# Optimization experiments

Hardware: AMD Instinct MI355X
Metric: run time of the kernel (lower is better)

## Reference

```python
"""Two layers of a hybrid decoder trunk with parallel head groups (Hymba-style).

Inputs:
  x         (BATCH, SEQ, D_MODEL)  residual stream
  p         (DEPTH, BATCH, SEQ, PLE_DIM) per-layer input embeddings
  positions (BATCH, SEQ) int32 token positions (used for rotary angles)
  plus per-layer weights stacked along a leading DEPTH axis.
Output: (BATCH, SEQ, D_MODEL).

Per layer (sandwich RMSNorm around every sub-layer):
  h += 1/2 * post(SwiGLU_a(pre(h)))
  h +=       post(W_out [ norm(MLA heads) ; norm(dilated-window heads) ])
  h += 1/2 * post(SwiGLU_b(pre(h)))
  h +=       post((p[i] W_ple) * sigmoid(pre(h) W_gate))
"""
import jax, jax.numpy as jnp
from jax import lax

D_MODEL = 1024
BATCH = 4
SEQ = 8192
DEPTH = 2

PLE_DIM = 256
D_MIX = D_MODEL
MLA_HEADS = 8
MLA_NOPE = 64
MLA_ROPE = 32
MLA_V = 64
Q_LORA = 256
KV_LORA = 128
DIL_HEADS = 8
DIL_HEAD_DIM = 64
DIL_CONFIGS = ((128, 1), (512, 4), (2048, 16))
D_FF = 2816
MACARON = 0.5
ROPE_THETA = 10000.0
EPS = 1e-6
Q_BLOCK = 128
NEG = -1e30
N_NORMS = 8

MLA_WIDTH = MLA_HEADS * MLA_V
DIL_WIDTH = DIL_HEADS * DIL_HEAD_DIM
N_IN = Q_LORA + KV_LORA + MLA_ROPE + 3 * DIL_WIDTH


def rmsnorm(x, g):
    xf = x.astype(jnp.float32)
    y = xf * lax.rsqrt(jnp.mean(xf * xf, axis=-1, keepdims=True) + EPS)
    return (y * g.astype(jnp.float32)).astype(x.dtype)


def rope_tables(positions, dim, dtype):
    inv = ROPE_THETA ** (-jnp.arange(0, dim, 2, dtype=jnp.float32) / dim)
    ang = positions.astype(jnp.float32)[..., None] * inv
    return jnp.cos(ang)[:, :, None, :].astype(dtype), jnp.sin(ang)[:, :, None, :].astype(dtype)


def apply_rope(x, cos, sin):
    x1, x2 = jnp.split(x, 2, axis=-1)
    return jnp.concatenate([x1 * cos - x2 * sin, x2 * cos + x1 * sin], axis=-1)


def swiglu(x, w_gate, w_up, w_down):
    return (jax.nn.silu(x @ w_gate) * (x @ w_up)) @ w_down


def mla_attention(q_nope, q_rope, k_nope, k_rope, v):
    """Causal MLA attention swept over 128-query blocks.
    q_nope (B,S,H,NOPE), q_rope (B,S,H,ROPE), k_nope (B,S,H,NOPE), k_rope (B,S,ROPE), v (B,S,H,V)."""
    B, S, H, _ = q_nope.shape
    nb = S // Q_BLOCK
    scale = (MLA_NOPE + MLA_ROPE) ** -0.5
    key_pos = jnp.arange(S)

    def block(n):
        start = n * Q_BLOCK
        qn = lax.dynamic_slice_in_dim(q_nope, start, Q_BLOCK, axis=1)
        qr = lax.dynamic_slice_in_dim(q_rope, start, Q_BLOCK, axis=1)
        s = (jnp.einsum('bqhd,bkhd->bhqk', qn, k_nope)
             + jnp.einsum('bqhd,bkd->bhqk', qr, k_rope)).astype(jnp.float32) * scale
        q_pos = start + jnp.arange(Q_BLOCK)
        causal = key_pos[None, :] <= q_pos[:, None]
        s = jnp.where(causal[None, None], s, NEG)
        w = jax.nn.softmax(s, axis=-1).astype(v.dtype)
        return jnp.einsum('bhqk,bkhd->bqhd', w, v)

    out = lax.map(block, jnp.arange(nb))
    return out.transpose(1, 0, 2, 3, 4).reshape(B, S, H * v.shape[-1])


def dilated_branch(q, k, v, window, dilation):
    """Causal dilated sliding window: query t attends to t, t-d, ..., t-window.
    Keys are gathered by stride: each residue class mod d becomes a contiguous
    subsequence on which a banded window of window//d (+self) is applied.
    Returns output (B,S,H,dh) and log softmax denominator (B,S,H) in float32."""
    B, S, H, dh = q.shape
    L = S // dilation
    w_sub = window // dilation
    nb = -(-L // Q_BLOCK)
    Lp = nb * Q_BLOCK

    def to_sub(t):
        t = t.reshape(B, L, dilation, H, dh).transpose(0, 2, 1, 3, 4).reshape(B * dilation, L, H, dh)
        t = jnp.pad(t, ((0, 0), (0, Lp - L), (0, 0), (0, 0)))
        return t.reshape(B * dilation, nb, Q_BLOCK, H, dh)

    def with_prev(t):
        prev = jnp.pad(t, ((0, 0), (1, 0), (0, 0), (0, 0), (0, 0)))[:, :-1]
        return jnp.concatenate([prev, t], axis=2)

    qs, ks, vs = to_sub(q), to_sub(k), to_sub(v)
    kk, vv = with_prev(ks), with_prev(vs)
    s = jnp.einsum('gnqhd,gnkhd->gnhqk', qs, kk).astype(jnp.float32) * (dh ** -0.5)
    qi = jnp.arange(Q_BLOCK)[:, None]
    ki = jnp.arange(2 * Q_BLOCK)[None, :]
    dist = qi + Q_BLOCK - ki
    key_sub = jnp.arange(nb)[:, None, None] * Q_BLOCK + ki[None] - Q_BLOCK
    valid = (dist >= 0)[None] & (dist <= w_sub)[None] & (key_sub >= 0)
    s = jnp.where(valid[None, :, None], s, NEG)
    m = jnp.max(s, axis=-1, keepdims=True)
    e = jnp.exp(s - m)
    den = jnp.sum(e, axis=-1, keepdims=True)
    lse = (m + jnp.log(den))[..., 0]
    o = jnp.einsum('gnhqk,gnkhd->gnqhd', (e / den).astype(v.dtype), vv)
    o = (o.reshape(B * dilation, Lp, H, dh)[:, :L]
         .reshape(B, dilation, L, H, dh).transpose(0, 2, 1, 3, 4).reshape(B, S, H, dh))
    lse = (lse.transpose(0, 1, 3, 2).reshape(B * dilation, Lp, H)[:, :L]
           .reshape(B, dilation, L, H).transpose(0, 2, 1, 3).reshape(B, S, H))
    return o, lse


def dilated_attention(q, k, v):
    outs, lses = [], []
    for window, dilation in DIL_CONFIGS:
        o, l = dilated_branch(q, k, v, window, dilation)
        outs.append(o)
        lses.append(l)
    wts = jax.nn.softmax(jnp.stack(lses, axis=0), axis=0).astype(q.dtype)
    return jnp.einsum('kbsh,kbshd->bshd', wts, jnp.stack(outs, axis=0))


def hybrid_mixer(h, cos_m, sin_m, cos_d, sin_d, w_in, q_norm, w_q_up, kv_norm, w_kv_up, grp_gain, w_out):
    B, S, _ = h.shape
    z = h @ w_in
    c0 = Q_LORA
    c1 = c0 + KV_LORA
    c2 = c1 + MLA_ROPE
    q_lat, kv_lat, k_rope, qkv_d = jnp.split(z, [c0, c1, c2], axis=-1)
    q = (rmsnorm(q_lat, q_norm) @ w_q_up).reshape(B, S, MLA_HEADS, MLA_NOPE + MLA_ROPE)
    q_nope = q[..., :MLA_NOPE]
    q_rope = apply_rope(q[..., MLA_NOPE:], cos_m, sin_m)
    kv = (rmsnorm(kv_lat, kv_norm) @ w_kv_up).reshape(B, S, MLA_HEADS, MLA_NOPE + MLA_V)
    k_nope, v_mla = kv[..., :MLA_NOPE], kv[..., MLA_NOPE:]
    k_rope = apply_rope(k_rope[:, :, None, :], cos_m, sin_m)[:, :, 0]
    o_mla = mla_attention(q_nope, q_rope, k_nope, k_rope, v_mla)
    qd, kd, vd = [t.reshape(B, S, DIL_HEADS, DIL_HEAD_DIM) for t in jnp.split(qkv_d, 3, axis=-1)]
    qd = apply_rope(qd, cos_d, sin_d)
    kd = apply_rope(kd, cos_d, sin_d)
    o_dil = dilated_attention(qd, kd, vd).reshape(B, S, DIL_WIDTH)
    merged = jnp.concatenate([rmsnorm(o_mla, grp_gain[:MLA_WIDTH]),
                              rmsnorm(o_dil, grp_gain[MLA_WIDTH:])], axis=-1)
    return merged @ w_out


def setup_inputs(seed: int = 0) -> dict:
    key = jax.random.key(seed)
    ks = jax.random.split(key, 16)
    f32 = jnp.float32

    def w(k, shape, fan_in):
        return jax.random.normal(k, shape, f32) * (fan_in ** -0.5)

    def gain(k, shape):
        return 1.0 + 0.02 * jax.random.normal(k, shape, f32)

    return {
        "x": jax.random.normal(ks[0], (BATCH, SEQ, D_MODEL), f32),
        "p": jax.random.normal(ks[1], (DEPTH, BATCH, SEQ, PLE_DIM), f32),
        "positions": jnp.broadcast_to(jnp.arange(SEQ, dtype=jnp.int32), (BATCH, SEQ)),
        "norm_gains": gain(ks[2], (DEPTH, N_NORMS, D_MODEL)),
        "w_in": w(ks[3], (DEPTH, D_MODEL, N_IN), D_MODEL),
        "q_norm": gain(ks[4], (DEPTH, Q_LORA)),
        "w_q_up": w(ks[5], (DEPTH, Q_LORA, MLA_HEADS * (MLA_NOPE + MLA_ROPE)), Q_LORA),
        "kv_norm": gain(ks[6], (DEPTH, KV_LORA)),
        "w_kv_up": w(ks[7], (DEPTH, KV_LORA, MLA_HEADS * (MLA_NOPE + MLA_V)), KV_LORA),
        "group_out_norm": gain(ks[8], (DEPTH, D_MIX)),
        "w_out": w(ks[9], (DEPTH, D_MIX, D_MODEL), D_MIX),
        "ffn_gate": w(ks[10], (DEPTH, 2, D_MODEL, D_FF), D_MODEL),
        "ffn_up": w(ks[11], (DEPTH, 2, D_MODEL, D_FF), D_MODEL),
        "ffn_down": w(ks[12], (DEPTH, 2, D_FF, D_MODEL), D_FF),
        "w_ple": w(ks[13], (DEPTH, PLE_DIM, D_MODEL), PLE_DIM),
        "w_ple_gate": w(ks[14], (DEPTH, D_MODEL, D_MODEL), D_MODEL),
    }


def reference(x, p, positions, norm_gains, w_in, q_norm, w_q_up, kv_norm, w_kv_up,
              group_out_norm, w_out, ffn_gate, ffn_up, ffn_down, w_ple, w_ple_gate):
    cos_m, sin_m = rope_tables(positions, MLA_ROPE, x.dtype)
    cos_d, sin_d = rope_tables(positions, DIL_HEAD_DIM, x.dtype)
    h = x
    for i in range(DEPTH):
        g = norm_gains[i]
        f = swiglu(rmsnorm(h, g[0]), ffn_gate[i, 0], ffn_up[i, 0], ffn_down[i, 0])
        h = h + MACARON * rmsnorm(f, g[1])
        mix = hybrid_mixer(rmsnorm(h, g[2]), cos_m, sin_m, cos_d, sin_d, w_in[i], q_norm[i],
                           w_q_up[i], kv_norm[i], w_kv_up[i], group_out_norm[i], w_out[i])
        h = h + rmsnorm(mix, g[3])
        f = swiglu(rmsnorm(h, g[4]), ffn_gate[i, 1], ffn_up[i, 1], ffn_down[i, 1])
        h = h + MACARON * rmsnorm(f, g[5])
        gate = jax.nn.sigmoid(rmsnorm(h, g[6]) @ w_ple_gate[i])
        h = h + rmsnorm((p[i].astype(h.dtype) @ w_ple[i]) * gate, g[7])
    return h
```

## Files before the change

### kernel.hip

```cpp
#include <hip/hip_runtime.h>
#include <hip/hip_cooperative_groups.h>
#include <cstdio>
#include <cstdint>
#include <cmath>
namespace cg = cooperative_groups;
namespace pg8 {
#define PG8_LAS __attribute__((address_space(3)))
typedef unsigned short bf16_t;
typedef short bf16x8 __attribute__((ext_vector_type(8)));
typedef float f32x4 __attribute__((ext_vector_type(4)));
typedef unsigned u32x4 __attribute__((ext_vector_type(4)));
constexpr int BM = 256, BK = 64, HALF = 128, HTB = HALF * BK * 2  , STAGE_BYTES = 8 * HTB, NXCD = 8, WGM = 8;

__host__ __device__ __forceinline__ int lds_byte(int r, int c) { const int st = (r >> 4) * 2 + (c >> 5), rr = r & 15, cc = c & 31, ob = rr * 64 + cc * 2; return st * 1024 + (ob ^ (((ob >> 9) & 1) << 5)); }
__host__ __device__ __forceinline__ void stage_rc(int b, int& R, int& C) { const int st = b / 1024, sb = b % 1024, swz = sb ^ (((sb >> 9) & 1) << 5); R = (st >> 1) * 16 + swz / 64; C = (st & 1) * 32 + (swz % 64) / 2; }
__host__ __device__ __forceinline__ int perm32(int rho) { const int n = rho >> 4, i = rho & 15; return 8 * (i >> 2) + 4 * n + (i & 3); }

struct Unit { int pm, pn; };
struct Gemm { const bf16_t* A; const bf16_t* Bt; int M, N, K; };

struct StaticOrder {
    int nM, nN, nwg, G, c;
    __host__ __device__ void init(int M, int N, int G_, int c_) { nM = M / BM; nN = N / BM; nwg = nM * nN; G = G_; c = c_; }
    __host__ __device__ bool next(int i, Unit& u) const {
// ... 298 lines not shown
                        }
                    u32x4 w; w.x = ::pk2(o[0], o[1]); w.y = ::pk2(o[2], o[3]); w.z = ::pk2(o[4], o[5]); w.w = ::pk2(o[6], o[7]);
                    *(u32x4*)(O + off) = w;
                }
    }
};
}

__device__ __forceinline__ void tr_item(const float* W, int K, int N, int k0, int n0, bf16* WT, int drow0, int ldk, int dk, LAS float* scr, int lane) {
#pragma unroll 8
    for (int i = 0; i < 32; ++i) { const int kk = 2 * i + (lane >> 5); scr[kk * 33 + (lane & 31)] = W[(size_t)(k0 + kk) * N + n0 + (lane & 31)]; }
    asm volatile("s_waitcnt lgkmcnt(0)" ::: "memory");
    const int c = lane & 7;
#pragma unroll
    for (int j = 0; j < 4; ++j) { const int n = (lane >> 3) + 8 * j; const LAS float* s = scr + (8 * c) * 33 + n;
        v4u o; o.x = pk2(s[0 * 33], s[1 * 33]); o.y = pk2(s[2 * 33], s[3 * 33]); o.z = pk2(s[4 * 33], s[5 * 33]); o.w = pk2(s[6 * 33], s[7 * 33]);
        *(v4u*)(WT + (size_t)(drow0 + n) * ldk + dk + k0 + 8 * c) = o; }
    asm volatile("s_waitcnt lgkmcnt(0)" ::: "memory");
}
__device__ __forceinline__ void tr_matrix_item(const float* W, int K, int N, bf16* WT, int mode, int item, LAS float* scr, int lane, int ldk = 0, int dk = 0) {
    const int nblk = N / 32, kb = item / nblk, nb = item % nblk, k0 = 64 * kb, n0 = 32 * nb;
    int drow0 = n0;
    if (mode != 0) drow0 = 256 * (n0 >> 7) + (n0 & 127) + (mode == 2 ? 128 : 0);
    tr_item(W, K, N, k0, n0, WT, drow0, ldk ? ldk : K, dk, scr, lane);
}
__device__ __forceinline__ void convert_weights(const Params& P, unsigned char* ws, int layer, LAS unsigned char* lds, int gw, int NGW, int wave, int lane) {
    LAS float* scr = (LAS float*)(lds + wave * 16384);
    bf16* WB = (bf16*)(ws + OFF_WB);
    const float* w_in = P.in[4] + (size_t)layer * D * NIN;
    const float* w_qup = P.in[6] + (size_t)layer * QL * 768;
    const float* w_kvup = P.in[8] + (size_t)layer * KVL * 1024;
    const float* w_out = P.in[10] + (size_t)layer * D * D;
    const float* fg = P.in[11] + (size_t)layer * 2 * D * FF;
    const float* fu = P.in[12] + (size_t)layer * 2 * D * FF;
    const float* fd = P.in[13] + (size_t)layer * 2 * FF * D;
    const float* w_ple = P.in[14] + (size_t)layer * PLE * D;
    const float* w_pg = P.in[15] + (size_t)layer * D * D;
    constexpr int I_FIN = (D / 64) * (FF / 32);
    constexpr int I_FDN = (FF / 64) * (D / 32);
    constexpr int I_IN = (D / 64) * (NIN / 32);
    constexpr int I_QUP = (QL / 64) * (768 / 32);
    constexpr int I_KVUP = (KVL / 64) * (1024 / 32);
    constexpr int I_DD = (D / 64) * (D / 32);
    constexpr int I_PLE = (PLE / 64) * (D / 32);
    constexpr int NITEMS = 4 * I_FIN + 2 * I_FDN + I_IN + I_QUP + I_KVUP + 2 * I_DD + I_PLE;
    for (int it = gw; it < NITEMS; it += NGW) {
        int r = it;
        if (r < I_FIN) { tr_matrix_item(fg, D, FF, WB + WE_FIN_A, 1, r, scr, lane); continue; } r -= I_FIN;
        if (r < I_FIN) { tr_matrix_item(fu, D, FF, WB + WE_FIN_A, 2, r, scr, lane); continue; } r -= I_FIN;
        if (r < I_FIN) { tr_matrix_item(fg + (size_t)D * FF, D, FF, WB + WE_FIN_B, 1, r, scr, lane); continue; } r -= I_FIN;
        if (r < I_FIN) { tr_matrix_item(fu + (size_t)D * FF, D, FF, WB + WE_FIN_B, 2, r, scr, lane); continue; } r -= I_FIN;
        if (r < I_FDN) { tr_matrix_item(fd, FF, D, WB + WE_FDN_A, 0, r, scr, lane); continue; } r -= I_FDN;
        if (r < I_FDN) { tr_matrix_item(fd + (size_t)FF * D, FF, D, WB + WE_FDN_B, 0, r, scr, lane); continue; } r -= I_FDN;
        if (r < I_IN) { tr_matrix_item(w_in, D, NIN, WB + WE_IN, 0, r, scr, lane); continue; } r -= I_IN;
        if (r < I_QUP) { tr_matrix_item(w_qup, QL, 768, WB + WE_QUP, 0, r, scr, lane, 384, 0); continue; } r -= I_QUP;
        if (r < I_KVUP) { tr_matrix_item(w_kvup, KVL, 1024, WB + WE_QUP + (size_t)768 * 384, 0, r, scr, lane, 384, 256); continue; } r -= I_KVUP;
        if (r < I_DD) { tr_matrix_item(w_out, D, D, WB + WE_OUT, 0, r, scr, lane); continue; } r -= I_DD;
        if (r < I_PLE) { tr_matrix_item(w_ple, PLE, D, WB + WE_PLE, 0, r, scr, lane); continue; } r -= I_PLE;
        tr_matrix_item(w_pg, D, D, WB + WE_PG, 0, r, scr, lane);
    }
    {
        v4u* qk = (v4u*)(WB + WE_QUP); unsigned z0_ = 0u; asm volatile("" : "+v"(z0_)); const v4u z = {z0_, z0_, z0_, z0_};
        const int gt = gw * 64 + lane, NTT = NGW * 64;
        for (int i = gt; i < 768 * 16; i += NTT) { const int row = i >> 4, ch = i & 15; qk[(size_t)row * 48 + 32 + ch] = z; }
        for (int i = gt; i < 1024 * 32; i += NTT) { const int row = 768 + (i >> 5), ch = i & 31; qk[(size_t)row * 48 + ch] = z; }
    }
}

__device__ __forceinline__ void rope_tables(const Params& P, unsigned char* ws, int gtid, int NT) {
    const int* pos = (const int*)P.in[2];
    float* cosM = (float*)(ws + OFF_TAB); float* sinM = cosM + (size_t)T * 16; float* cosD = sinM + (size_t)T * 16; float* sinD = cosD + (size_t)T * 32;
    for (int e = gtid; e < T * 48; e += NT) {
        const int tok = e / 48, i = e % 48;
        const float inv = (i < 16) ? INV_M[i] : INV_D[i - 16];
        const float ang = (float)pos[tok] * inv;
        double tt = (double)ang * 0.15915494309189535; tt -= __builtin_rint(tt);
        const float rev = (float)tt;
        const float c = __builtin_amdgcn_cosf(rev), s = __builtin_amdgcn_sinf(rev);
        if (i < 16) { cosM[(size_t)tok * 16 + i] = c; sinM[(size_t)tok * 16 + i] = s; }
        else { cosD[(size_t)tok * 32 + i - 16] = c; sinD[(size_t)tok * 32 + i - 16] = s; }
    }
}

template <bool HAS_F>
__device__ __forceinline__ void resnorm_rows(const float* hin, float* hout, const bf16* f, float alpha, const float* ga, const float* gb, bf16* xn, int gw, int NGW, int lane) {
    for (int m = gw; m < T; m += NGW) {
        const fx4* hr = (const fx4*)(hin + (size_t)m * D) + lane;
        fx4 hv[4];
#pragma unroll
        for (int j = 0; j < 4; ++j) hv[j] = hr[64 * j];
        if (HAS_F) {
            const v2u* fr = (const v2u*)(f + (size_t)m * D) + lane;
            fx4 fv[4]; float ss = 0.f;
#pragma unroll
            for (int j = 0; j < 4; ++j) { const v2u w = fr[64 * j]; fv[j] = (fx4){bflo(w.x), bfhi(w.x), bflo(w.y), bfhi(w.y)}; ss += (fv[j].x * fv[j].x + fv[j].y * fv[j].y) + (fv[j].z * fv[j].z + fv[j].w * fv[j].w); }
            const float rstd = fast_rsq(wave_sum(ss) * (1.0f / D) + EPS) * alpha;
            fx4* ho = (fx4*)(hout + (size_t)m * D) + lane;
#pragma unroll
            for (int j = 0; j < 4; ++j) { const fx4 g = ((const fx4*)ga)[lane + 64 * j]; hv[j] = hv[j] + fv[j] * g * rstd; ho[64 * j] = hv[j]; }
        } else {
            fx4* ho = (fx4*)(hout + (size_t)m * D) + lane;
#pragma unroll
            for (int j = 0; j < 4; ++j) ho[64 * j] = hv[j];
        }
        float s2 = 0.f;
#pragma unroll
        for (int j = 0; j < 4; ++j) s2 += (hv[j].x * hv[j].x + hv[j].y * hv[j].y) + (hv[j].z * hv[j].z + hv[j].w * hv[j].w);
        const float rstd2 = fast_rsq(wave_sum(s2) * (1.0f / D) + EPS);
        v2u* xo = (v2u*)(xn + (size_t)m * D) + lane;
#pragma unroll
        for (int j = 0; j < 4; ++j) { const fx4 g = ((const fx4*)gb)[lane + 64 * j]; const fx4 y = hv[j] * g * rstd2; xo[64 * j] = (v2u){pk2(y.x, y.y), pk2(y.z, y.w)}; }
    }
}

__device__ __forceinline__ void mixer_prep_rows(const Params& P, unsigned char* ws, int layer, int gw, int NGW, int lane) {
    bf16* Z = (bf16*)(ws + OFF_HID); bf16* qkv = (bf16*)(ws + OFF_QLN); bf16* Kc = (bf16*)(ws + OFF_KCAT);
    const float* cosM = (const float*)(ws + OFF_TAB); const float* sinM = cosM + (size_t)T * 16; const float* cosD = sinM + (size_t)T * 16; const float* sinD = cosD + (size_t)T * 32;
    const float* qn = P.in[5] + (size_t)layer * QL; const float* kvn = P.in[7] + (size_t)layer * KVL;
    for (int m = gw; m < T; m += NGW) {
        bf16* z = Z + (size_t)m * NINP;
        {
            const v2u w = ((const v2u*)z)[lane]; const fx4 v = {bflo(w.x), bfhi(w.x), bflo(w.y), bfhi(w.y)};
            const float ss = (v.x * v.x + v.y * v.y) + (v.z * v.z + v.w * v.w);
            const float rstd = fast_rsq(wave_sum(ss) * (1.0f / QL) + EPS);
            const fx4 g = ((const fx4*)qn)[lane]; const fx4 y = v * g * rstd;
            ((v2u*)(qkv + (size_t)m * 384))[lane] = (v2u){pk2(y.x, y.y), pk2(y.z, y.w)};
        }
        {
            const unsigned w = ((const unsigned*)(z + 256))[lane]; const float a = bflo(w), b = bfhi(w);
            const float rstd = fast_rsq(wave_sum(a * a + b * b) * (1.0f / KVL) + EPS);
            const fx2 g = ((const fx2*)kvn)[lane];
            ((unsigned*)(qkv + (size_t)m * 384 + 256))[lane] = pk2(a * g.x * rstd, b * g.y * rstd);
        }
        if (lane < 16) {
            const float x1 = __uint_as_float((unsigned)z[384 + lane] << 16), x2 = __uint_as_float((unsigned)z[400 + lane] << 16);
            const float c = cosM[(size_t)m * 16 + lane], s = sinM[(size_t)m * 16 + lane];
            const unsigned o = pk2(x1 * c - x2 * s, x2 * c + x1 * s);
            bf16* kr = Kc + (size_t)m * 768 + 64 + lane;
#pragma unroll
            for (int h = 0; h < 8; ++h) { kr[h * 96] = (bf16)(o & 0xffffu); kr[h * 96 + 16] = (bf16)(o >> 16); }
        }
        {
            const int head = lane >> 3, c4 = lane & 7;
            const fx4 cs = ((const fx4*)(cosD + (size_t)m * 32))[c4], sn = ((const fx4*)(sinD + (size_t)m * 32))[c4];
#pragma unroll
            for (int w = 0; w < 2; ++w) {
                bf16* base = z + (w == 0 ? 416 : 928) + head * 64 + 4 * c4;
                const v2u a = *(const v2u*)base, b = *(const v2u*)(base + 32);
                const fx4 x1 = {bflo(a.x), bfhi(a.x), bflo(a.y), bfhi(a.y)}, x2 = {bflo(b.x), bfhi(b.x), bflo(b.y), bfhi(b.y)};
                const fx4 o1 = x1 * cs - x2 * sn, o2 = x2 * cs + x1 * sn;
                *(v2u*)base = (v2u){pk2(o1.x, o1.y), pk2(o1.z, o1.w)};
                *(v2u*)(base + 32) = (v2u){pk2(o2.x, o2.y), pk2(o2.z, o2.w)};
            }
        }
    }
}

__device__ __forceinline__ void merge_rows(const Params& P, unsigned char* ws, int layer, int gw, int NGW, int lane) {
    bf16* XN = (bf16*)(ws + OFF_XN); const bf16* Fb = (const bf16*)(ws + OFF_F); const float* LSE = (const float*)(ws + OFF_LSE);
    const float* gg = P.in[9] + (size_t)layer * D;
    const int head = lane >> 3;
    for (int m = gw; m < T; m += NGW) {
        const v4u wm = *(const v4u*)(XN + (size_t)m * D + 8 * lane);
        const v4u w2 = *(const v4u*)(XN + (size_t)m * D + 512 + 8 * lane);
        const v4u w0 = *(const v4u*)(Fb + (size_t)m * 512 + 8 * lane);
        const v4u w1 = *(const v4u*)(Fb + (size_t)T * 512 + (size_t)m * 512 + 8 * lane);
        const float L0 = LSE[(size_t)m * 8 + head], L1 = LSE[(size_t)T * 8 + (size_t)m * 8 + head], L2 = LSE[(size_t)2 * T * 8 + (size_t)m * 8 + head];
        const float mx = fmaxf(L0, fmaxf(L1, L2));
        float e0 = fast_exp2(L0 - mx), e1 = fast_exp2(L1 - mx), e2 = fast_exp2(L2 - mx);
        const float inv = fast_rcp(e0 + e1 + e2); e0 *= inv; e1 *= inv; e2 *= inv;
        float om[8] = {bflo(wm.x), bfhi(wm.x), bflo(wm.y), bfhi(wm.y), bflo(wm.z), bfhi(wm.z), bflo(wm.w), bfhi(wm.w)};
        float a0[8] = {bflo(w0.x), bfhi(w0.x), bflo(w0.y), bfhi(w0.y), bflo(w0.z), bfhi(w0.z), bflo(w0.w), bfhi(w0.w)};
        float a1[8] = {bflo(w1.x), bfhi(w1.x), bflo(w1.y), bfhi(w1.y), bflo(w1.z), bfhi(w1.z), bflo(w1.w), bfhi(w1.w)};
        float a2[8] = {bflo(w2.x), bfhi(w2.x), bflo(w2.y), bfhi(w2.y), bflo(w2.z), bfhi(w2.z), bflo(w2.w), bfhi(w2.w)};
        float od[8]; float ssm = 0.f, ssd = 0.f;
#pragma unroll
        for (int e = 0; e < 8; ++e) { od[e] = e0 * a0[e] + e1 * a1[e] + e2 * a2[e]; ssm += om[e] * om[e]; ssd += od[e] * od[e]; }
        const float rm = fast_rsq(wave_sum(ssm) * (1.0f / 512) + EPS), rd = fast_rsq(wave_sum(ssd) * (1.0f / 512) + EPS);
        const fx4 gm0 = ((const fx4*)gg)[2 * lane], gm1 = ((const fx4*)gg)[2 * lane + 1], gd0 = ((const fx4*)(gg + 512))[2 * lane], gd1 = ((const fx4*)(gg + 512))[2 * lane + 1];
        v4u o;
        o.x = pk2(om[0] * gm0.x * rm, om[1] * gm0.y * rm); o.y = pk2(om[2] * gm0.z * rm, om[3] * gm0.w * rm); o.z = pk2(om[4] * gm1.x * rm, om[5] * gm1.y * rm); o.w = pk2(om[6] * gm1.z * rm, om[7] * gm1.w * rm);
        *(v4u*)(XN + (size_t)m * D + 8 * lane) = o;
        o.x = pk2(od[0] * gd0.x * rd, od[1] * gd0.y * rd); o.y = pk2(od[2] * gd0.z * rd, od[3] * gd0.w * rd); o.z = pk2(od[4] * gd1.x * rd, od[5] * gd1.y * rd); o.w = pk2(od[6] * gd1.z * rd, od[7] * gd1.w * rd);
        *(v4u*)(XN + (size_t)m * D + 512 + 8 * lane) = o;
// ... 179 lines not shown
        const bool need = (64 * t <= qw0 + 31) && (64 * t + 63 >= qw0 - 128);
        if (need) {
            const LAS unsigned char* kb_ = lds + (t - t_lo) * BUFB; const LAS unsigned char* vb_ = kb_ + KBYTES + vlane;
            fx16 p[2];
#pragma unroll
            for (int kb = 0; kb < 2; ++kb) {
#pragma unroll
                for (int r = 0; r < 16; ++r) p[kb][r] = 0.f;
#pragma unroll
                for (int ds = 0; ds < NDS; ++ds) {
                    const hx8 kf = *(const LAS hx8*)(kb_ + (32 * kb + r32) * KRS + (16 * ds + 8 * hi) * 2);
                    p[kb] = __builtin_amdgcn_mfma_f32_32x32x16_bf16(kf, qf[ds], p[kb], 0, 0, 0);
                }
            }
            const bool domask = WIN || (64 * t + 63 > qw0);
            float mx = -INFINITY;
            if (domask) {
#pragma unroll
                for (int kb = 0; kb < 2; ++kb)
#pragma unroll
                    for (int r = 0; r < 16; ++r) {
                        const int kv = 64 * t + 32 * kb + (r & 3) + 8 * (r >> 2) + 4 * hi;
                        const bool ok = (kv <= qpos) && (!WIN || (qpos - kv <= 128));
                        const float v = ok ? p[kb][r] : -INFINITY; p[kb][r] = v; mx = fmaxf(mx, v);
                    }
            } else {
#pragma unroll
                for (int kb = 0; kb < 2; ++kb)
#pragma unroll
                    for (int r = 0; r < 16; ++r) mx = fmaxf(mx, p[kb][r]);
            }
            mx = fmaxf(mx, __shfl_xor(mx, 32));
            const float mnew = fmaxf(m_run, mx * a.c);
            const float muse = (mnew == -INFINITY) ? 0.f : mnew;
            const float alpha = fast_exp2(m_run - muse);
            m_run = mnew;
            float rs = 0.f;
#pragma unroll
            for (int kb = 0; kb < 2; ++kb)
#pragma unroll
                for (int r = 0; r < 16; ++r) { const float e = fast_exp2(__builtin_fmaf(p[kb][r], a.c, -muse)); p[kb][r] = e; rs += e; }
            l_run = l_run * alpha + rs;
#pragma unroll
            for (int r = 0; r < 16; ++r) { o[0][r] *= alpha; o[1][r] *= alpha; }
            hx8 pb[4];
#pragma unroll
            for (int ks = 0; ks < 4; ++ks) { const int kb = ks >> 1, s8 = (ks & 1) * 8;
                pb[ks] = __builtin_bit_cast(hx8, (v4u){pk2(p[kb][s8 + 0], p[kb][s8 + 1]), pk2(p[kb][s8 + 2], p[kb][s8 + 3]), pk2(p[kb][s8 + 4], p[kb][s8 + 5]), pk2(p[kb][s8 + 6], p[kb][s8 + 7])}); }
#pragma unroll
            for (int db = 0; db < 2; ++db)
#pragma unroll
                for (int ks = 0; ks < 4; ++ks) {
                    const hx4 lo = __builtin_bit_cast(hx4, __builtin_amdgcn_ds_read_tr16_b64_v4i16((LAS hx4*)(vb_ + db * 4096 + ks * 1024)));
                    const hx4 hh = __builtin_bit_cast(hx4, __builtin_amdgcn_ds_read_tr16_b64_v4i16((LAS hx4*)(vb_ + db * 4096 + ks * 1024 + 512)));
                    const hx8 vf = {lo[0], lo[1], lo[2], lo[3], hh[0], hh[1], hh[2], hh[3]};
                    o[db] = __builtin_amdgcn_mfma_f32_32x32x16_bf16(vf, pb[ks], o[db], 0, 0, 0);
                }
        }
    }
    const float lt = l_run + __shfl_xor(l_run, 32);
    const float inv = fast_rcp(lt);
    bf16* orow = a.O + (long)qpos * a.os;
#pragma unroll
    for (int db = 0; db < 2; ++db)
#pragma unroll
        for (int g = 0; g < 4; ++g) {
            const v2u w = {pk2(o[db][4 * g] * inv, o[db][4 * g + 1] * inv), pk2(o[db][4 * g + 2] * inv, o[db][4 * g + 3] * inv)};
            *(v2u*)(orow + 32 * db + 8 * g + 4 * hi) = w;
        }
    if (WIN) { if (hi == 0) a.L[(long)qpos * a.ls] = m_run + __builtin_amdgcn_logf(lt); }
    __syncthreads();
}

__device__ __forceinline__ void attention_phase(unsigned char* ws, LAS unsigned char* lds) {
    int bx_ = blockIdx.x; asm volatile("" : "+s"(bx_));
    const int G = gridDim.x, c = bx_;
    const float* cosM = (const float*)(ws + OFF_TAB); const float* sinM = cosM + (size_t)T * 16;
    bf16* XN = (bf16*)(ws + OFF_XN); bf16* Fb = (bf16*)(ws + OFF_F); float* LSE = (float*)(ws + OFF_LSE);
    const bf16* Z = (const bf16*)(ws + OFF_HID); const bf16* Qb = (const bf16*)(ws + OFF_Q);
    const bf16* Kc = (const bf16*)(ws + OFF_KCAT); const bf16* Vm = (const bf16*)(ws + OFF_V);
#ifdef EXP_MLA2
    for (int rep_ = 0; rep_ < 2; ++rep_)
#endif
    for (int pi = c; pi < 512; pi += G) {
        const int bh = pi >> 4, s = pi & 15, b = bh >> 3, h = bh & 7;
        const size_t tok0 = (size_t)b * SEQ;
        AttnArgs a;
        a.Q = Qb + tok0 * 768 + h * 96; a.qs = 768; a.K = Kc + tok0 * 768 + h * 96; a.ks = 768; a.V = Vm + tok0 * 512 + h * 64; a.vs = 512;
        a.O = XN + tok0 * D + h * 64; a.os = D; a.L = nullptr; a.ls = 0; a.cosT = cosM + tok0 * 16; a.sinT = sinM + tok0 * 16;
        a.c = 0.10206207261596577f * 1.4426950408889634f;
        for (int half = 0; half < 2; ++half) { a.q0 = half ? 256 * s : 256 * (31 - s); attn_unit<96, false>(lds, a); }
    }
#ifdef EXP_DIL2
    for (int rep_ = 0; rep_ < 2; ++rep_)
#endif
    for (int u = c; u < 3072; u += G) {
        const int br = u >> 10, rem = u & 1023, b = rem >> 8, h = (rem >> 5) & 7, idx = rem & 31;
        const int dil = (br == 0) ? 1 : (br == 1 ? 4 : 16); const int nsub = 32 / dil; const int r = idx / nsub, n = idx % nsub;
        const size_t tok0 = (size_t)b * SEQ + r;
        AttnArgs a;
        a.Q = Z + tok0 * NINP + 416 + h * 64; a.qs = NINP * dil; a.K = Z + tok0 * NINP + 928 + h * 64; a.ks = a.qs; a.V = Z + tok0 * NINP + 1440 + h * 64; a.vs = a.qs;
        if (br < 2) { a.O = Fb + (size_t)br * T * 512 + tok0 * 512 + h * 64; a.os = 512 * dil; }
        else { a.O = XN + tok0 * D + 512 + h * 64; a.os = D * dil; }
        a.L = LSE + (size_t)br * T * 8 + tok0 * 8 + h; a.ls = 8 * dil; a.cosT = nullptr; a.sinT = nullptr;
        a.c = 0.125f * 1.4426950408889634f; a.q0 = 256 * n;
        attn_unit_win(lds, a);
    }
}

#define XB_TMO      128
#define XB_XCNT(j)  (256  + 64 * (j))
#define XB_XSUB(j)  (1280 + 64 * (j))
#define XB_XGEN(j)  (2304 + 64 * (j))
#define XB_TOP      3328
#define XB_TOPGEN   3392
#define XCD_BAR_WORDS 3456
#define XB_SPIN_CAP (1u << 18)

__device__ __forceinline__ unsigned xb_ld(unsigned* p)              { return __hip_atomic_load(p, __ATOMIC_RELAXED, __HIP_MEMORY_SCOPE_AGENT); }
__device__ __forceinline__ unsigned xb_add(unsigned* p, unsigned v) { return __hip_atomic_fetch_add(p, v, __ATOMIC_RELAXED, __HIP_MEMORY_SCOPE_AGENT); }
__device__ __forceinline__ unsigned xb_xcc_id() { return (unsigned)__builtin_amdgcn_s_getreg((3 << 11) | 20) & 0xFu; }
#define XB_SPIN(cond, bar) do { unsigned _sp = 0; while (cond) { __builtin_amdgcn_s_sleep(1); \
    if ((++_sp & 255u) == 0u) { if (xb_ld(&(bar)[XB_TMO])) break; if (_sp > XB_SPIN_CAP) { atomicAdd(&(bar)[XB_TMO], 1u); break; } } } } while (0)

struct XcdBarrier {
    unsigned* bar; unsigned x;
    volatile LAS unsigned* st;
};

__device__ __forceinline__ XcdBarrier xcd_barrier_post(unsigned* bar, volatile LAS unsigned* st) {
    XcdBarrier b; b.bar = bar; b.x = xb_xcc_id(); b.st = st;
    if (threadIdx.x == 0) (void)xb_add(&bar[XB_XCNT(b.x)], 1u);
    return b;
}
__device__ __forceinline__ void xcd_barrier_complete(unsigned* bar, unsigned x, unsigned& nloc, unsigned& nx) {
    const unsigned G = gridDim.x * gridDim.y * gridDim.z;
    unsigned sum, cnt, mine, sp = 0u;
    for (;;) {
        sum = 0u; cnt = 0u; mine = 0u;
#pragma unroll
        for (unsigned j = 0; j < 16; ++j) { const unsigned c = xb_ld(&bar[XB_XCNT(j)]); sum += c; cnt += (c > 0u) ? 1u : 0u; mine = (j == x) ? c : mine; }
        if (sum == G) break;
        __builtin_amdgcn_s_sleep(1);
        if ((++sp & 255u) == 0u) { if (xb_ld(&bar[XB_TMO])) break; if (sp > XB_SPIN_CAP) { atomicAdd(&bar[XB_TMO], 1u); break; } }
    }
    nloc = mine > 0u ? mine : 1u; nx = cnt > 0u ? cnt : 1u;
}

__device__ __forceinline__ void xcd_barrier(const XcdBarrier& b) {
    asm volatile("s_waitcnt vmcnt(0)" ::: "memory");
    __syncthreads();
    if (threadIdx.x == 0) {
        unsigned* bar = b.bar;
        __builtin_amdgcn_s_waitcnt(0);
        unsigned nloc = b.st[0], nx = b.st[1];
        if (nloc == 0u) { xcd_barrier_complete(bar, b.x, nloc, nx); b.st[0] = nloc; b.st[1] = nx; }
        const unsigned old = xb_add(&bar[XB_XSUB(b.x)], 1u);
        const unsigned gen = old / nloc;
        if (old + 1u == (gen + 1u) * nloc) {
            __builtin_amdgcn_fence(__ATOMIC_RELEASE, "agent");
            asm volatile("s_waitcnt vmcnt(0)" ::: "memory");
            const unsigned og = xb_add(&bar[XB_TOP], 1u);
            const unsigned tg = og / nx;
            if (og + 1u == (tg + 1u) * nx) xb_add(&bar[XB_TOPGEN], 1u);
            else XB_SPIN(xb_ld(&bar[XB_TOPGEN]) == tg, bar);
            __builtin_amdgcn_fence(__ATOMIC_ACQUIRE, "agent");
            xb_add(&bar[XB_XGEN(b.x)], 1u);
            asm volatile("s_waitcnt vmcnt(0)" ::: "memory");
        } else {
            XB_SPIN(xb_ld(&bar[XB_XGEN(b.x)]) == gen, bar);
            __builtin_amdgcn_fence(__ATOMIC_ACQUIRE, "agent");
            asm volatile("s_waitcnt vmcnt(0)" ::: "memory");
        }
    }
    __syncthreads();
}


#ifdef NO_GEMM
#define GEMM_PHASE(EPI, Aptr, Bptr, Nn, Kk, Eobj) do { (void)(Eobj); } while (0)
#else
#define GEMM_PHASE(EPI, Aptr, Bptr, Nn, Kk, Eobj) do { int bx_ = blockIdx.x; asm volatile("" : "+s"(bx_)); pg8::Gemm g_{(const pg8::bf16_t*)(Aptr), (const pg8::bf16_t*)(Bptr), T, (Nn), (Kk)}; pg8::StaticOrder S_; S_.init(T, (Nn), (int)gridDim.x, bx_); \
    pg8::gemm_phase<EPI, pg8::StaticOrder, true, true>(lds, g_, S_, (Eobj)); } while (0)
#endif
#define PH_IDS int tid = threadIdx.x; asm volatile("" : "+v"(tid)); const int lane = tid & 63, wave = __builtin_amdgcn_readfirstlane(tid >> 6); int bxp = blockIdx.x; asm volatile("" : "+s"(bxp)); \
    const int gw = bxp * 8 + wave, NGW = gridDim.x * 8, gtid = bxp * NTHREADS + tid, NT = gridDim.x * NTHREADS; (void)lane; (void)gw; (void)NGW; (void)gtid; (void)NT;
#define GASP(T_, p_) ((T_*)(__attribute__((address_space(1))) T_*)(p_))
#define PH_WS unsigned char* ws = P.ws;
#define WP(off) ((bf16*)(ws + (off)))
#define WBP(eoff) ((bf16*)(ws + OFF_WB) + (eoff))

__global__ void __launch_bounds__(NTHREADS, 2) mega_fwd(Params Pk) {
    Params P;
#pragma unroll
    for (int i = 0; i < 16; ++i) P.in[i] = GASP(const float, Pk.in[i]);
    P.out = GASP(float, Pk.out); P.ws = GASP(unsigned char, Pk.ws);
    extern __shared__ __attribute__((aligned(16))) unsigned char lds_raw[];
    LAS unsigned char* lds = (LAS unsigned char*)lds_raw;
    cg::grid_group grid = cg::this_grid();
    volatile LAS unsigned* bst = (volatile LAS unsigned*)(lds + 131072);
    if (threadIdx.x < 2) bst[threadIdx.x] = 0u;
    __syncthreads();
    const XcdBarrier bar = xcd_barrier_post((unsigned*)(P.ws + OFF_BAR), bst);
#define GSYNC() xcd_barrier(bar)

    { PH_IDS PH_WS
      convert_weights(P, ws, 0, lds, gw, NGW, wave, lane);
      rope_tables(P, ws, gtid, NT);
      resnorm_rows<false>(P.in[0], P.out, nullptr, 0.f, nullptr, P.in[3], WP(OFF_XN), gw, NGW, lane); }
    grid.sync();

    { const int layer = 0;
        { PH_WS pg8::EpiSwiglu E{WP(OFF_HID), FF}; GEMM_PHASE(pg8::EpiSwiglu, WP(OFF_XN), WBP(WE_FIN_A), 2 * FF, D, E); }
        GSYNC();
        { PH_WS pg8::EpiBf16<0> E{WP(OFF_F), D, nullptr, 0, 0, 1.f}; GEMM_PHASE(pg8::EpiBf16<0>, WP(OFF_HID), WBP(WE_FDN_A), D, FF, E); }
        GSYNC();
        { PH_IDS PH_WS const float* gains = P.in[3] + (size_t)layer * 8 * D;
          resnorm_rows<true>(P.out, P.out, WP(OFF_F), 0.5f, gains + 1 * D, gains + 2 * D, WP(OFF_XN), gw, NGW, lane); }
        GSYNC();
        { PH_WS pg8::EpiBf16<0> E{WP(OFF_HID), NINP, nullptr, 0, 0, 1.f}; GEMM_PHASE(pg8::EpiBf16<0>, WP(OFF_XN), WBP(WE_IN), NINP, D, E); }
        GSYNC();
        { PH_IDS PH_WS mixer_prep_rows(P, ws, layer, gw, NGW, lane); }
        GSYNC();
        { PH_WS pg8::EpiQKV E{WP(OFF_Q), WP(OFF_KCAT), WP(OFF_V)}; int kq_ = 384; asm volatile("" : "+s"(kq_)); GEMM_PHASE(pg8::EpiQKV, WP(OFF_QLN), WBP(WE_QUP), 1792, kq_, E); }
        GSYNC();
#ifndef NO_ATTN
        { PH_WS attention_phase(ws, lds); }
#endif
        GSYNC();
#ifdef EXP_SYNC
        for (int rep_ = 0; rep_ < 16; ++rep_) GSYNC();
#endif
        { PH_IDS PH_WS merge_rows(P, ws, layer, gw, NGW, lane); }
        GSYNC();
        { PH_WS pg8::EpiBf16<0> E{WP(OFF_F), D, nullptr, 0, 0, 1.f}; GEMM_PHASE(pg8::EpiBf16<0>, WP(OFF_XN), WBP(WE_OUT), D, D, E); }
        GSYNC();
        { PH_IDS PH_WS const float* gains = P.in[3] + (size_t)layer * 8 * D;
          resnorm_rows<true>(P.out, P.out, WP(OFF_F), 1.0f, gains + 3 * D, gains + 4 * D, WP(OFF_XN), gw, NGW, lane);
          convert_p(P, ws, layer, gtid, NT); }
        GSYNC();
        { PH_WS pg8::EpiSwiglu E{WP(OFF_HID), FF}; GEMM_PHASE(pg8::EpiSwiglu, WP(OFF_XN), WBP(WE_FIN_B), 2 * FF, D, E); }
        GSYNC();
        { PH_WS pg8::EpiBf16<0> E{WP(OFF_F), D, nullptr, 0, 0, 1.f}; GEMM_PHASE(pg8::EpiBf16<0>, WP(OFF_HID), WBP(WE_FDN_B), D, FF, E); }
        GSYNC();
        { PH_IDS PH_WS const float* gains = P.in[3] + (size_t)layer * 8 * D;
          resnorm_rows<true>(P.out, P.out, WP(OFF_F), 0.5f, gains + 5 * D, gains + 6 * D, WP(OFF_XN), gw, NGW, lane); }
        { PH_WS pg8::EpiBf16<0> E{WP(OFF_HID), D, nullptr, 0, 0, 1.f}; GEMM_PHASE(pg8::EpiBf16<0>, WP(OFF_QLN), WBP(WE_PLE), D, PLE, E); }
        GSYNC();
        { PH_WS pg8::EpiGate E{WP(OFF_F), WP(OFF_HID), D}; GEMM_PHASE(pg8::EpiGate, WP(OFF_XN), WBP(WE_PG), D, D, E); }
        GSYNC();
        { PH_IDS PH_WS const float* gains = P.in[3] + (size_t)layer * 8 * D;
          resnorm_rows<true>(P.out, P.out, WP(OFF_F), 1.0f, gains + 7 * D, P.in[3] + (size_t)((layer + 1) & 1) * 8 * D, WP(OFF_XN), gw, NGW, lane);
          if (layer == 0) convert_weights(P, ws, 1, lds, gw, NGW, wave, lane); }
        if (layer == 0) GSYNC();
    }
    { const int layer = 1;
        { PH_WS pg8::EpiSwiglu E{WP(OFF_HID), FF}; GEMM_PHASE(pg8::EpiSwiglu, WP(OFF_XN), WBP(WE_FIN_A), 2 * FF, D, E); }
        GSYNC();
        { PH_WS pg8::EpiBf16<0> E{WP(OFF_F), D, nullptr, 0, 0, 1.f}; GEMM_PHASE(pg8::EpiBf16<0>, WP(OFF_HID), WBP(WE_FDN_A), D, FF, E); }
        GSYNC();
        { PH_IDS PH_WS const float* gains = P.in[3] + (size_t)layer * 8 * D;
          resnorm_rows<true>(P.out, P.out, WP(OFF_F), 0.5f, gains + 1 * D, gains + 2 * D, WP(OFF_XN), gw, NGW, lane); }
        GSYNC();
        { PH_WS pg8::EpiBf16<0> E{WP(OFF_HID), NINP, nullptr, 0, 0, 1.f}; GEMM_PHASE(pg8::EpiBf16<0>, WP(OFF_XN), WBP(WE_IN), NINP, D, E); }
        GSYNC();
        { PH_IDS PH_WS mixer_prep_rows(P, ws, layer, gw, NGW, lane); }
        GSYNC();
        { PH_WS pg8::EpiQKV E{WP(OFF_Q), WP(OFF_KCAT), WP(OFF_V)}; int kq_ = 384; asm volatile("" : "+s"(kq_)); GEMM_PHASE(pg8::EpiQKV, WP(OFF_QLN), WBP(WE_QUP), 1792, kq_, E); }
        GSYNC();
#ifndef NO_ATTN
        { PH_WS attention_phase(ws, lds); }
#endif
        GSYNC();
#ifdef EXP_SYNC
        for (int rep_ = 0; rep_ < 16; ++rep_) GSYNC();
#endif
        { PH_IDS PH_WS merge_rows(P, ws, layer, gw, NGW, lane); }
        GSYNC();
        { PH_WS pg8::EpiBf16<0> E{WP(OFF_F), D, nullptr, 0, 0, 1.f}; GEMM_PHASE(pg8::EpiBf16<0>, WP(OFF_XN), WBP(WE_OUT), D, D, E); }
        GSYNC();
        { PH_IDS PH_WS const float* gains = P.in[3] + (size_t)layer * 8 * D;
          resnorm_rows<true>(P.out, P.out, WP(OFF_F), 1.0f, gains + 3 * D, gains + 4 * D, WP(OFF_XN), gw, NGW, lane);
          convert_p(P, ws, layer, gtid, NT); }
        GSYNC();
        { PH_WS pg8::EpiSwiglu E{WP(OFF_HID), FF}; GEMM_PHASE(pg8::EpiSwiglu, WP(OFF_XN), WBP(WE_FIN_B), 2 * FF, D, E); }
        GSYNC();
        { PH_WS pg8::EpiBf16<0> E{WP(OFF_F), D, nullptr, 0, 0, 1.f}; GEMM_PHASE(pg8::EpiBf16<0>, WP(OFF_HID), WBP(WE_FDN_B), D, FF, E); }
        GSYNC();
        { PH_IDS PH_WS const float* gains = P.in[3] + (size_t)layer * 8 * D;
          resnorm_rows<true>(P.out, P.out, WP(OFF_F), 0.5f, gains + 5 * D, gains + 6 * D, WP(OFF_XN), gw, NGW, lane); }
        { PH_WS pg8::EpiBf16<0> E{WP(OFF_HID), D, nullptr, 0, 0, 1.f}; GEMM_PHASE(pg8::EpiBf16<0>, WP(OFF_QLN), WBP(WE_PLE), D, PLE, E); }
        GSYNC();
        { PH_WS pg8::EpiGate E{WP(OFF_F), WP(OFF_HID), D}; GEMM_PHASE(pg8::EpiGate, WP(OFF_XN), WBP(WE_PG), D, D, E); }
        GSYNC();
        { PH_IDS PH_WS const float* gains = P.in[3] + (size_t)layer * 8 * D;
          resnorm_rows<true>(P.out, P.out, WP(OFF_F), 1.0f, gains + 7 * D, P.in[3] + (size_t)((layer + 1) & 1) * 8 * D, WP(OFF_XN), gw, NGW, lane);
          if (layer == 0) convert_weights(P, ws, 1, lds, gw, NGW, wave, lane); }
        if (layer == 0) GSYNC();
    }
}

extern "C" void kernel_launch(void* const* d_in, const int* in_sizes, int n_in, void* d_out, int out_size, void* d_ws, size_t ws_size, hipStream_t stream) {
    static int grid = 0;
    if (grid == 0) {
        if (n_in != 16 || out_size != T * D || ws_size < WS_NEED) { fprintf(stderr, "kernel_launch: unexpected shapes (n_in %d out %d ws %zu)\n", n_in, out_size, ws_size); grid = -1; return; }
        int dev = 0, cus = 0, per_cu = 0;
        hipGetDevice(&dev); hipDeviceGetAttribute(&cus, hipDeviceAttributeMultiprocessorCount, dev);
        hipFuncSetAttribute((const void*)mega_fwd, hipFuncAttributeMaxDynamicSharedMemorySize, LDS_BYTES);
        hipOccupancyMaxActiveBlocksPerMultiprocessor(&per_cu, (const void*)mega_fwd, NTHREADS, LDS_BYTES);
        (void)hipGetLastError();
        if (per_cu < 1) fprintf(stderr, "kernel_launch: occupancy query says %d\n", per_cu);
        grid = cus;
    }
    if (grid < 0) return;
    if (hipMemsetAsync((char*)d_ws + OFF_BAR, 0, BAR_BYTES, stream) != hipSuccess) { fprintf(stderr, "kernel_launch: memset failed\n"); return; }
    Params p{};
    for (int i = 0; i < 16; ++i) p.in[i] = (const float*)d_in[i];
    p.out = (float*)d_out; p.ws = (unsigned char*)d_ws;
    void* args[] = {&p};
    hipError_t e = hipLaunchCooperativeKernel((const void*)mega_fwd, dim3(grid), dim3(NTHREADS), args, LDS_BYTES, stream);
    if (e != hipSuccess) fprintf(stderr, "cooperative launch failed: %s (grid %d)\n", hipGetErrorString(e), grid);
}
```

Baseline: 5.250 ms.

## Keep residual stream in bf16 between layers and remap MLA attention units per XCD

The residual stream is now kept as bf16 inside the output buffer, using a row stride of 2048 bf16 in the fp32 buffer, between sub-layers. It is widened to fp32 only in the final resnorm of the last layer. This halves residual read and write traffic in each resnorm phase, at the cost of rounding the residual to bf16 after every sub-layer, which may hurt accuracy. Separately, when the grid is 256, MLA attention work units are remapped so each XCD processes contiguous batch-head groups, aiming at better L2 locality for K and V.

```diff
diff --git a/kernel.hip b/kernel.hip
--- a/kernel.hip
+++ b/kernel.hip
@@ -404,24 +404,34 @@
     }
 }
 
-template <bool HAS_F>
-__device__ __forceinline__ void resnorm_rows(const float* hin, float* hout, const bf16* f, float alpha, const float* ga, const float* gb, bf16* xn, int gw, int NGW, int lane) {
+template <bool HAS_F, bool HIN_BF, bool HOUT_BF>
+__device__ __forceinline__ void resnorm_rows(const void* hin, void* hout, const bf16* f, float alpha, const float* ga, const float* gb, bf16* xn, int gw, int NGW, int lane) {
     for (int m = gw; m < T; m += NGW) {
-        const fx4* hr = (const fx4*)(hin + (size_t)m * D) + lane;
         fx4 hv[4];
-#pragma unroll
-        for (int j = 0; j < 4; ++j) hv[j] = hr[64 * j];
+        if (HIN_BF) {
+            const v2u* hr = (const v2u*)((const bf16*)hin + (size_t)m * 2048) + lane;
+#pragma unroll
+            for (int j = 0; j < 4; ++j) { const v2u w = hr[64 * j]; hv[j] = (fx4){bflo(w.x), bfhi(w.x), bflo(w.y), bfhi(w.y)}; }
+        } else {
+            const fx4* hr = (const fx4*)((const float*)hin + (size_t)m * D) + lane;
+#pragma unroll
+            for (int j = 0; j < 4; ++j) hv[j] = hr[64 * j];
+        }
         if (HAS_F) {
             const v2u* fr = (const v2u*)(f + (size_t)m * D) + lane;
             fx4 fv[4]; float ss = 0.f;
 #pragma unroll
             for (int j = 0; j < 4; ++j) { const v2u w = fr[64 * j]; fv[j] = (fx4){bflo(w.x), bfhi(w.x), bflo(w.y), bfhi(w.y)}; ss += (fv[j].x * fv[j].x + fv[j].y * fv[j].y) + (fv[j].z * fv[j].z + fv[j].w * fv[j].w); }
             const float rstd = fast_rsq(wave_sum(ss) * (1.0f / D) + EPS) * alpha;
-            fx4* ho = (fx4*)(hout + (size_t)m * D) + lane;
-#pragma unroll
-            for (int j = 0; j < 4; ++j) { const fx4 g = ((const fx4*)ga)[lane + 64 * j]; hv[j] = hv[j] + fv[j] * g * rstd; ho[64 * j] = hv[j]; }
+#pragma unroll
+            for (int j = 0; j < 4; ++j) { const fx4 g = ((const fx4*)ga)[lane + 64 * j]; hv[j] = hv[j] + fv[j] * g * rstd; }
+        }
+        if (HOUT_BF) {
+            v2u* ho = (v2u*)((bf16*)hout + (size_t)m * 2048) + lane;
+#pragma unroll
+            for (int j = 0; j < 4; ++j) ho[64 * j] = (v2u){pk2(hv[j].x, hv[j].y), pk2(hv[j].z, hv[j].w)};
         } else {
-            fx4* ho = (fx4*)(hout + (size_t)m * D) + lane;
+            fx4* ho = (fx4*)((float*)hout + (size_t)m * D) + lane;
 #pragma unroll
             for (int j = 0; j < 4; ++j) ho[64 * j] = hv[j];
         }
@@ -767,7 +777,9 @@
 #ifdef EXP_MLA2
     for (int rep_ = 0; rep_ < 2; ++rep_)
 #endif
-    for (int pi = c; pi < 512; pi += G) {
+    for (int pi0 = c, rnd = 0; pi0 < 512; pi0 += G, ++rnd) {
+        int pi = pi0;
+        if (G == 256) { const int xcd = c & 7, j = c >> 3; pi = ((4 * xcd + 2 * rnd + (j >> 4)) << 4) | (j & 15); }
         const int bh = pi >> 4, s = pi & 15, b = bh >> 3, h = bh & 7;
         const size_t tok0 = (size_t)b * SEQ;
         AttnArgs a;
@@ -892,7 +904,7 @@
     { PH_IDS PH_WS
       convert_weights(P, ws, 0, lds, gw, NGW, wave, lane);
       rope_tables(P, ws, gtid, NT);
-      resnorm_rows<false>(P.in[0], P.out, nullptr, 0.f, nullptr, P.in[3], WP(OFF_XN), gw, NGW, lane); }
+      resnorm_rows<false, false, true>(P.in[0], P.out, nullptr, 0.f, nullptr, P.in[3], WP(OFF_XN), gw, NGW, lane); }
     grid.sync();
 
     { const int layer = 0;
@@ -901,7 +913,7 @@
         { PH_WS pg8::EpiBf16<0> E{WP(OFF_F), D, nullptr, 0, 0, 1.f}; GEMM_PHASE(pg8::EpiBf16<0>, WP(OFF_HID), WBP(WE_FDN_A), D, FF, E); }
         GSYNC();
         { PH_IDS PH_WS const float* gains = P.in[3] + (size_t)layer * 8 * D;
-          resnorm_rows<true>(P.out, P.out, WP(OFF_F), 0.5f, gains + 1 * D, gains + 2 * D, WP(OFF_XN), gw, NGW, lane); }
+          resnorm_rows<true, true, true>(P.out, P.out, WP(OFF_F), 0.5f, gains + 1 * D, gains + 2 * D, WP(OFF_XN), gw, NGW, lane); }
         GSYNC();
         { PH_WS pg8::EpiBf16<0> E{WP(OFF_HID), NINP, nullptr, 0, 0, 1.f}; GEMM_PHASE(pg8::EpiBf16<0>, WP(OFF_XN), WBP(WE_IN), NINP, D, E); }
         GSYNC();
@@ -921,7 +933,7 @@
         { PH_WS pg8::EpiBf16<0> E{WP(OFF_F), D, nullptr, 0, 0, 1.f}; GEMM_PHASE(pg8::EpiBf16<0>, WP(OFF_XN), WBP(WE_OUT), D, D, E); }
         GSYNC();
         { PH_IDS PH_WS const float* gains = P.in[3] + (size_t)layer * 8 * D;
-          resnorm_rows<true>(P.out, P.out, WP(OFF_F), 1.0f, gains + 3 * D, gains + 4 * D, WP(OFF_XN), gw, NGW, lane);
+          resnorm_rows<true, true, true>(P.out, P.out, WP(OFF_F), 1.0f, gains + 3 * D, gains + 4 * D, WP(OFF_XN), gw, NGW, lane);
           convert_p(P, ws, layer, gtid, NT); }
         GSYNC();
         { PH_WS pg8::EpiSwiglu E{WP(OFF_HID), FF}; GEMM_PHASE(pg8::EpiSwiglu, WP(OFF_XN), WBP(WE_FIN_B), 2 * FF, D, E); }
@@ -929,13 +941,14 @@
         { PH_WS pg8::EpiBf16<0> E{WP(OFF_F), D, nullptr, 0, 0, 1.f}; GEMM_PHASE(pg8::EpiBf16<0>, WP(OFF_HID), WBP(WE_FDN_B), D, FF, E); }
         GSYNC();
         { PH_IDS PH_WS const float* gains = P.in[3] + (size_t)layer * 8 * D;
-          resnorm_rows<true>(P.out, P.out, WP(OFF_F), 0.5f, gains + 5 * D, gains + 6 * D, WP(OFF_XN), gw, NGW, lane); }
+          resnorm_rows<true, true, true>(P.out, P.out, WP(OFF_F), 0.5f, gains + 5 * D, gains + 6 * D, WP(OFF_XN), gw, NGW, lane); }
         { PH_WS pg8::EpiBf16<0> E{WP(OFF_HID), D, nullptr, 0, 0, 1.f}; GEMM_PHASE(pg8::EpiBf16<0>, WP(OFF_QLN), WBP(WE_PLE), D, PLE, E); }
         GSYNC();
         { PH_WS pg8::EpiGate E{WP(OFF_F), WP(OFF_HID), D}; GEMM_PHASE(pg8::EpiGate, WP(OFF_XN), WBP(WE_PG), D, D, E); }
         GSYNC();
         { PH_IDS PH_WS const float* gains = P.in[3] + (size_t)layer * 8 * D;
-          resnorm_rows<true>(P.out, P.out, WP(OFF_F), 1.0f, gains + 7 * D, P.in[3] + (size_t)((layer + 1) & 1) * 8 * D, WP(OFF_XN), gw, NGW, lane);
+          if (layer == 1) resnorm_rows<true, true, false>(P.out, P.out, WP(OFF_F), 1.0f, gains + 7 * D, P.in[3], WP(OFF_XN), gw, NGW, lane);
+          else resnorm_rows<true, true, true>(P.out, P.out, WP(OFF_F), 1.0f, gains + 7 * D, P.in[3] + (size_t)8 * D, WP(OFF_XN), gw, NGW, lane);
           if (layer == 0) convert_weights(P, ws, 1, lds, gw, NGW, wave, lane); }
         if (layer == 0) GSYNC();
     }
@@ -945,7 +958,7 @@
         { PH_WS pg8::EpiBf16<0> E{WP(OFF_F), D, nullptr, 0, 0, 1.f}; GEMM_PHASE(pg8::EpiBf16<0>, WP(OFF_HID), WBP(WE_FDN_A), D, FF, E); }
         GSYNC();
         { PH_IDS PH_WS const float* gains = P.in[3] + (size_t)layer * 8 * D;
-          resnorm_rows<true>(P.out, P.out, WP(OFF_F), 0.5f, gains + 1 * D, gains + 2 * D, WP(OFF_XN), gw, NGW, lane); }
+          resnorm_rows<true, true, true>(P.out, P.out, WP(OFF_F), 0.5f, gains + 1 * D, gains + 2 * D, WP(OFF_XN), gw, NGW, lane); }
         GSYNC();
         { PH_WS pg8::EpiBf16<0> E{WP(OFF_HID), NINP, nullptr, 0, 0, 1.f}; GEMM_PHASE(pg8::EpiBf16<0>, WP(OFF_XN), WBP(WE_IN), NINP, D, E); }
         GSYNC();
@@ -965,7 +978,7 @@
         { PH_WS pg8::EpiBf16<0> E{WP(OFF_F), D, nullptr, 0, 0, 1.f}; GEMM_PHASE(pg8::EpiBf16<0>, WP(OFF_XN), WBP(WE_OUT), D, D, E); }
         GSYNC();
         { PH_IDS PH_WS const float* gains = P.in[3] + (size_t)layer * 8 * D;
-          resnorm_rows<true>(P.out, P.out, WP(OFF_F), 1.0f, gains + 3 * D, gains + 4 * D, WP(OFF_XN), gw, NGW, lane);
+          resnorm_rows<true, true, true>(P.out, P.out, WP(OFF_F), 1.0f, gains + 3 * D, gains + 4 * D, WP(OFF_XN), gw, NGW, lane);
           convert_p(P, ws, layer, gtid, NT); }
         GSYNC();
         { PH_WS pg8::EpiSwiglu E{WP(OFF_HID), FF}; GEMM_PHASE(pg8::EpiSwiglu, WP(OFF_XN), WBP(WE_FIN_B), 2 * FF, D, E); }
@@ -973,13 +986,14 @@
         { PH_WS pg8::EpiBf16<0> E{WP(OFF_F), D, nullptr, 0, 0, 1.f}; GEMM_PHASE(pg8::EpiBf16<0>, WP(OFF_HID), WBP(WE_FDN_B), D, FF, E); }
         GSYNC();
         { PH_IDS PH_WS const float* gains = P.in[3] + (size_t)layer * 8 * D;
-          resnorm_rows<true>(P.out, P.out, WP(OFF_F), 0.5f, gains + 5 * D, gains + 6 * D, WP(OFF_XN), gw, NGW, lane); }
+          resnorm_rows<true, true, true>(P.out, P.out, WP(OFF_F), 0.5f, gains + 5 * D, gains + 6 * D, WP(OFF_XN), gw, NGW, lane); }
         { PH_WS pg8::EpiBf16<0> E{WP(OFF_HID), D, nullptr, 0, 0, 1.f}; GEMM_PHASE(pg8::EpiBf16<0>, WP(OFF_QLN), WBP(WE_PLE), D, PLE, E); }
         GSYNC();
         { PH_WS pg8::EpiGate E{WP(OFF_F), WP(OFF_HID), D}; GEMM_PHASE(pg8::EpiGate, WP(OFF_XN), WBP(WE_PG), D, D, E); }
         GSYNC();
         { PH_IDS PH_WS const float* gains = P.in[3] + (size_t)layer * 8 * D;
-          resnorm_rows<true>(P.out, P.out, WP(OFF_F), 1.0f, gains + 7 * D, P.in[3] + (size_t)((layer + 1) & 1) * 8 * D, WP(OFF_XN), gw, NGW, lane);
+          if (layer == 1) resnorm_rows<true, true, false>(P.out, P.out, WP(OFF_F), 1.0f, gains + 7 * D, P.in[3], WP(OFF_XN), gw, NGW, lane);
+          else resnorm_rows<true, true, true>(P.out, P.out, WP(OFF_F), 1.0f, gains + 7 * D, P.in[3] + (size_t)8 * D, WP(OFF_XN), gw, NGW, lane);
           if (layer == 0) convert_weights(P, ws, 1, lds, gw, NGW, wave, lane); }
         if (layer == 0) GSYNC();
     }
```

Measured after the change: 5.146 ms. 2.0% less time.
